# Optimization experiments

Hardware: AMD Instinct MI355X
Metric: run time of the kernel (lower is better)

## Reference

```python
import math
import jax, jax.numpy as jnp
from jax import lax
import numpy as np

D_MODEL = 1024
BATCH = 8
SEQ = 4096
DEPTH = 4

CTX_LEN = 256
GRID_W = 64

N_HEADS = 8
QK_NOPE_DIM = 128
QK_ROPE_DIM = 64
V_HEAD_DIM = 128
Q_LORA_RANK = 256
KV_LORA_RANK = 256
ROPE_BASE = 10000.0
Q_BLOCK = 128
MLA_SCALE = (QK_NOPE_DIM + QK_ROPE_DIM) ** -0.5
MLA_WIDTH = N_HEADS * V_HEAD_DIM

S5_WIDTH = 1024
S5_GROUP = 16
S5_GROUPS = S5_WIDTH // S5_GROUP
S5_STATE = 64
DT_MIN = 1e-3
DT_MAX = 1e-1

D_FF = 2816
FFN_RESIDUAL_WEIGHT = 0.5
N_ADA = 9
EPS = 1e-6

IN_SPLITS = (Q_LORA_RANK, KV_LORA_RANK, QK_ROPE_DIM, S5_WIDTH, D_MODEL)
IN_COLS = Q_LORA_RANK + KV_LORA_RANK + QK_ROPE_DIM + S5_WIDTH + 2 * D_MODEL


def rmsnorm(x, g):
    xf = x.astype(jnp.float32)
    y = xf * lax.rsqrt(jnp.mean(xf * xf, axis=-1, keepdims=True) + EPS)
    return (y * g.astype(jnp.float32)).astype(x.dtype)


def sublayer_in(h, g_pre, mod, s):
    return rmsnorm(h, g_pre) * (1 + mod[:, 3 * s + 1]) + mod[:, 3 * s]


def sublayer_out(h, y, g_post, mod, s, weight):
    return h + weight * mod[:, 3 * s + 2] * rmsnorm(y, g_post)


def swiglu(h, w_gate, w_up, w_down):
    return (jax.nn.silu(h @ w_gate) * (h @ w_up)) @ w_down


def axial_rope_tables(n_tokens):
    rows = n_tokens // GRID_W
    row = jnp.repeat(jnp.arange(rows, dtype=jnp.float32), GRID_W)
    col = jnp.tile(jnp.arange(GRID_W, dtype=jnp.float32), rows)
    n_freq = QK_ROPE_DIM // 4
    inv_freq = ROPE_BASE ** (-jnp.arange(n_freq, dtype=jnp.float32) / n_freq)
    ang_r = row[:, None] * inv_freq
    ang_c = col[:, None] * inv_freq
    ang = jnp.concatenate([ang_r, ang_r, ang_c, ang_c], axis=-1)
    return jnp.cos(ang), jnp.sin(ang)


def rotate_blocks(x):
    xb = x.reshape(x.shape[:-1] + (2, 2, QK_ROPE_DIM // 4))
    rot = jnp.stack([-xb[..., 1, :], xb[..., 0, :]], axis=-2)
    return rot.reshape(x.shape)


def apply_rope(x, cos, sin):
    return x * cos + rotate_blocks(x) * sin


def split_in_proj(z):
    idx = np.cumsum(IN_SPLITS).tolist()
    return jnp.split(z, idx, axis=-1)


def mla_queries(c_q, q_norm, w_uq):
    B, L = c_q.shape[:2]
    q = (rmsnorm(c_q, q_norm) @ w_uq).reshape(B, L, N_HEADS, QK_NOPE_DIM + QK_ROPE_DIM)
    return q[..., :QK_NOPE_DIM], q[..., QK_NOPE_DIM:]


def mla_keys_values(c_kv, kv_norm, w_ukv):
    B, L = c_kv.shape[:2]
    kv = (rmsnorm(c_kv, kv_norm) @ w_ukv).reshape(B, L, N_HEADS, QK_NOPE_DIM + V_HEAD_DIM)
    return kv[..., :QK_NOPE_DIM], kv[..., QK_NOPE_DIM:]


def mla_attend(q_n, q_r, k_n, k_r, v):
    s = jnp.einsum('bqhd,bkhd->bhqk', q_n, k_n) + jnp.einsum('bqhr,bkr->bhqk', q_r, k_r)
    p = jax.nn.softmax(s.astype(jnp.float32) * MLA_SCALE, axis=-1).astype(v.dtype)
    return jnp.einsum('bhqk,bkhd->bqhd', p, v)


def s5_discretise(a_re, a_im, log_dt, b_re, b_im):
    a = lax.complex(a_re.astype(jnp.float32), a_im.astype(jnp.float32))
    dt = jnp.exp(log_dt.astype(jnp.float32))[:, None]
    a_bar = jnp.exp(a * dt)
    b = lax.complex(b_re.astype(jnp.float32), b_im.astype(jnp.float32))
    b_bar = ((a_bar - 1.0) / a)[..., None] * b
    return a_bar, b_bar


def ssm_combine(e1, e2):
    a1, b1 = e1
    a2, b2 = e2
    return a1 * a2, a2 * b1 + b2


def s5_scan(u, a_bar, b_bar, reverse, init):
    L = u.shape[1]
    bu = jnp.einsum('blgc,gnc->blgn', u.astype(jnp.float32).astype(jnp.complex64), b_bar)
    if init is not None:
        first = L - 1 if reverse else 0
        bu = bu.at[:, first].add(a_bar * init)
    a = jnp.broadcast_to(a_bar, (1, L) + a_bar.shape)
    _, xs = lax.associative_scan(ssm_combine, (a, bu), reverse=reverse, axis=1)
    return xs


def s5_readout(xs, c_mat):
    return jnp.einsum('blgn,gcn->blgc', xs, c_mat).real


def s5_bidirectional(u_x, u_c, a_re, a_im, log_dt, b_re, b_im, c_re, c_im, d_skip, need_ctx_out):
    B, L, _ = u_x.shape
    Lc = u_c.shape[1]
    ux = u_x.reshape(B, L, S5_GROUPS, S5_GROUP)
    uc = u_c.reshape(B, Lc, S5_GROUPS, S5_GROUP)
    d32 = d_skip.astype(jnp.float32)
    y_x = d32 * u_x.astype(jnp.float32)
    y_c = d32 * u_c.astype(jnp.float32) if need_ctx_out else None
    for direction in range(2):
        reverse = direction == 1
        a_bar, b_bar = s5_discretise(a_re[direction], a_im[direction], log_dt[direction],
                                     b_re[direction], b_im[direction])
        c_mat = lax.complex(c_re[direction].astype(jnp.float32), c_im[direction].astype(jnp.float32))
        xs_c = s5_scan(uc, a_bar, b_bar, reverse, None)
        s_ctx = xs_c[:, 0] if reverse else xs_c[:, -1]
        xs_x = s5_scan(ux, a_bar, b_bar, reverse, s_ctx)
        y_x = y_x + s5_readout(xs_x, c_mat).reshape(B, L, S5_WIDTH)
        if need_ctx_out:
            y_c = y_c + s5_readout(xs_c, c_mat).reshape(B, Lc, S5_WIDTH)
    y_x = y_x.astype(u_x.dtype)
    if need_ctx_out:
        y_c = y_c.astype(u_c.dtype)
    return y_x, y_c


def s5_glu(y, glu_w, glu_b):
    z = jax.nn.gelu(y)
    return z * jax.nn.sigmoid(z @ glu_w + glu_b)


def token_mixer(h_x, h_c, cos, sin, need_ctx_out, w_in, q_norm, w_uq, kv_norm, w_ukv, w_o_mla,
                a_re, a_im, log_dt, b_re, b_im, c_re, c_im, d_skip, glu_w, glu_b, w_o_s5, w_out):
    B, L, _ = h_x.shape
    Lc = h_c.shape[1]
    cq_x, ckv_x, kr_x, u_x, gm_x, gs_x = split_in_proj(h_x @ w_in)
    cq_c, ckv_c, kr_c, u_c, gm_c, gs_c = split_in_proj(h_c @ w_in)

    qn_x, qr_x = mla_queries(cq_x, q_norm, w_uq)
    qr_x = apply_rope(qr_x, cos[:, None, :], sin[:, None, :])
    kr_x = apply_rope(kr_x, cos, sin)
    kn_x, v_x = mla_keys_values(ckv_x, kv_norm, w_ukv)
    kn_c, v_c = mla_keys_values(ckv_c, kv_norm, w_ukv)
    kn_all = jnp.concatenate([kn_x, kn_c], axis=1)
    kr_all = jnp.concatenate([kr_x, kr_c], axis=1)
    v_all = jnp.concatenate([v_x, v_c], axis=1)
    nb = L // Q_BLOCK

    def to_blocks(t):
        return jnp.moveaxis(t.reshape((B, nb, Q_BLOCK) + t.shape[2:]), 1, 0)

    o_x = lax.map(lambda qb: mla_attend(qb[0], qb[1], kn_all, kr_all, v_all),
                  (to_blocks(qn_x), to_blocks(qr_x)))
    o_x = jnp.moveaxis(o_x, 0, 1).reshape(B, L, MLA_WIDTH)
    y_mla_x = o_x @ w_o_mla

    s_x, s_c = s5_bidirectional(u_x, u_c, a_re, a_im, log_dt, b_re, b_im, c_re, c_im, d_skip, need_ctx_out)
    y_s5_x = s5_glu(s_x, glu_w, glu_b) @ w_o_s5

    y_x = (jax.nn.sigmoid(gm_x) * y_mla_x + jax.nn.sigmoid(gs_x) * y_s5_x) @ w_out
    if not need_ctx_out:
        return y_x, None
    qn_c, qr_c = mla_queries(cq_c, q_norm, w_uq)
    o_c = mla_attend(qn_c, qr_c, kn_c, kr_c, v_c).reshape(B, Lc, MLA_WIDTH)
    y_mla_c = o_c @ w_o_mla
    y_s5_c = s5_glu(s_c, glu_w, glu_b) @ w_o_s5
    y_c = (jax.nn.sigmoid(gm_c) * y_mla_c + jax.nn.sigmoid(gs_c) * y_s5_c) @ w_out
    return y_x, y_c


def setup_inputs(seed: int = 0) -> dict:
    key = jax.random.key(seed)
    ks = jax.random.split(key, 32)
    f32 = jnp.float32

    def nrm(k, shape, scale):
        return jax.random.normal(k, shape, f32) * scale

    def gain(k, shape):
        return 1.0 + 0.05 * jax.random.normal(k, shape, f32)

    ssm_shape = (DEPTH, 2, S5_GROUPS, S5_STATE)
    n_idx = jnp.arange(S5_STATE, dtype=f32)
    a_re = -0.5 + 0.01 * jax.random.normal(ks[14], ssm_shape, f32)
    a_im = jnp.pi * n_idx + 0.01 * jax.random.normal(ks[15], ssm_shape, f32)
    return {
        'x': nrm(ks[0], (BATCH, SEQ, D_MODEL), 1.0),
        'c': nrm(ks[1], (BATCH, D_MODEL), 1.0),
        'ctx': nrm(ks[2], (BATCH, CTX_LEN, D_MODEL), 1.0),
        'c_ctx': nrm(ks[3], (D_MODEL,), 1.0),
        'ada_w': nrm(ks[4], (DEPTH, D_MODEL, N_ADA * D_MODEL), 0.02),
        'ada_b': nrm(ks[5], (DEPTH, N_ADA * D_MODEL), 0.01),
        'norm_pre': gain(ks[6], (DEPTH, 3, D_MODEL)),
        'norm_post': gain(ks[7], (DEPTH, 3, D_MODEL)),
        'ffn_w_gate': nrm(ks[8], (DEPTH, 2, D_MODEL, D_FF), D_MODEL ** -0.5),
        'ffn_w_up': nrm(ks[9], (DEPTH, 2, D_MODEL, D_FF), D_MODEL ** -0.5),
        'ffn_w_down': nrm(ks[10], (DEPTH, 2, D_FF, D_MODEL), D_FF ** -0.5),
        'w_in': nrm(ks[11], (DEPTH, D_MODEL, IN_COLS), D_MODEL ** -0.5),
        'q_norm': gain(ks[12], (DEPTH, Q_LORA_RANK)),
        'w_uq': nrm(ks[13], (DEPTH, Q_LORA_RANK, N_HEADS * (QK_NOPE_DIM + QK_ROPE_DIM)), Q_LORA_RANK ** -0.5),
        'kv_norm': gain(ks[16], (DEPTH, KV_LORA_RANK)),
        'w_ukv': nrm(ks[17], (DEPTH, KV_LORA_RANK, N_HEADS * (QK_NOPE_DIM + V_HEAD_DIM)), KV_LORA_RANK ** -0.5),
        'w_o_mla': nrm(ks[18], (DEPTH, MLA_WIDTH, D_MODEL), MLA_WIDTH ** -0.5),
        's5_a_re': a_re,
        's5_a_im': a_im,
        's5_log_dt': jax.random.uniform(ks[19], (DEPTH, 2, S5_GROUPS), f32,
                                        minval=math.log(DT_MIN), maxval=math.log(DT_MAX)),
        's5_b_re': nrm(ks[20], (DEPTH, 2, S5_GROUPS, S5_STATE, S5_GROUP), (2 * S5_GROUP) ** -0.5),
        's5_b_im': nrm(ks[21], (DEPTH, 2, S5_GROUPS, S5_STATE, S5_GROUP), (2 * S5_GROUP) ** -0.5),
        's5_c_re': nrm(ks[22], (DEPTH, 2, S5_GROUPS, S5_GROUP, S5_STATE), S5_STATE ** -0.5),
        's5_c_im': nrm(ks[23], (DEPTH, 2, S5_GROUPS, S5_GROUP, S5_STATE), S5_STATE ** -0.5),
        's5_d': nrm(ks[24], (DEPTH, S5_WIDTH), 1.0),
        'glu_w': nrm(ks[25], (DEPTH, S5_WIDTH, S5_WIDTH), S5_WIDTH ** -0.5),
        'glu_b': nrm(ks[26], (DEPTH, S5_WIDTH), 0.01),
        'w_o_s5': nrm(ks[27], (DEPTH, S5_WIDTH, D_MODEL), S5_WIDTH ** -0.5),
        'w_out': nrm(ks[28], (DEPTH, D_MODEL, D_MODEL), D_MODEL ** -0.5),
    }


def reference(x, c, ctx, c_ctx, ada_w, ada_b, norm_pre, norm_post, ffn_w_gate, ffn_w_up, ffn_w_down,
              w_in, q_norm, w_uq, kv_norm, w_ukv, w_o_mla, s5_a_re, s5_a_im, s5_log_dt,
              s5_b_re, s5_b_im, s5_c_re, s5_c_im, s5_d, glu_w, glu_b, w_o_s5, w_out):
    B, L, _ = x.shape
    cos, sin = axial_rope_tables(L)
# ... rest of the reference not shown
```

## Files before the change

### kernel.hip

```cpp
#include <hip/hip_runtime.h>
#include <hip/hip_cooperative_groups.h>
#include <cstdio>
#include <cstdint>
namespace cg = cooperative_groups;
#ifndef MK_MULTI
#define MK_MULTI 0
#endif
#ifndef MK_PROBE
#define MK_PROBE 0
#endif
namespace pg8 {
#define PG8_LAS __attribute__((address_space(3)))
typedef unsigned short bf16_t;
typedef short bf16x8 __attribute__((ext_vector_type(8)));
typedef float f32x4 __attribute__((ext_vector_type(4)));
typedef unsigned u32x4 __attribute__((ext_vector_type(4)));
constexpr int BM = 256, BK = 64, HALF = 128, HTB = HALF * BK * 2  , STAGE_BYTES = 8 * HTB, NXCD = 8, WGM = 8;

__host__ __device__ __forceinline__ int lds_byte(int r, int c) { const int st = (r >> 4) * 2 + (c >> 5), rr = r & 15, cc = c & 31, ob = rr * 64 + cc * 2; return st * 1024 + (ob ^ (((ob >> 9) & 1) << 5)); }
__host__ __device__ __forceinline__ void stage_rc(int b, int& R, int& C) { const int st = b / 1024, sb = b % 1024, swz = sb ^ (((sb >> 9) & 1) << 5); R = (st >> 1) * 16 + swz / 64; C = (st & 1) * 32 + (swz % 64) / 2; }
__host__ __device__ __forceinline__ int perm32(int rho) { const int n = rho >> 4, i = rho & 15; return 8 * (i >> 2) + 4 * n + (i & 3); }

struct Unit { int pm, pn; };
struct Gemm { const bf16_t* A; const bf16_t* Bt; int M, N, K, lda; };
// ... 140 lines not shown
constexpr int R_LAT = NB * SEQ, R_CTX = NB * CTXL, R = R_LAT + R_CTX;
constexpr float EPS = 1e-6f;
constexpr int NCH = 34;
constexpr size_t W_GUA = 0, W_DA = W_GUA + (size_t)5632 * 1024, W_GUB = W_DA + (size_t)1024 * 2816, W_DB = W_GUB + (size_t)5632 * 1024,
                 W_IN = W_DB + (size_t)1024 * 2816, W_UQ = W_IN + (size_t)3840 * 1024, W_UKV = W_UQ + (size_t)1536 * 256, W_OMLA = W_UKV + (size_t)2048 * 256,
                 W_GLU = W_OMLA + (size_t)1024 * 1024, W_OS5 = W_GLU + (size_t)1024 * 1024, W_OUT = W_OS5 + (size_t)1024 * 1024, W_END = W_OUT + (size_t)1024 * 1024;
constexpr size_t al256(size_t x) { return (x + 255) & ~(size_t)255; }
constexpr size_t WS_CTL = 0, CTL_BYTES = 16384;
constexpr size_t WS_MOD = WS_CTL + CTL_BYTES;
constexpr size_t WS_ROPE = WS_MOD + al256((size_t)4 * 9 * 9216 * 4);
constexpr size_t WS_YSS = WS_ROPE + al256(64 * 16 * 8);
constexpr size_t WS_CSS = WS_YSS + al256((size_t)R * 16 * 4);
constexpr size_t WS_S5E = WS_CSS + al256((size_t)R * 8 * 4);
constexpr size_t S5_WE_BYTES = (size_t)2 * 64 * 128 * 256 * 2, S5_WY_BYTES = (size_t)64 * 256 * 512 * 2;
constexpr size_t WS_XC = WS_S5E + al256(S5_WE_BYTES + S5_WY_BYTES);
constexpr size_t WS_WL = WS_XC + al256((size_t)R_CTX * DM * 4);
constexpr size_t WS_H = WS_WL + al256(W_END * 2);
constexpr size_t WS_BIG = WS_H + al256((size_t)R * DM * 2);
constexpr size_t B_CQ = 0, B_U = B_CQ + (size_t)R * 768 * 2, B_Q = B_U + (size_t)R * 1024 * 2, B_KV = B_Q + (size_t)R * 1536 * 2, B_SG = B_KV + (size_t)R * 2048 * 2, B_END = B_SG + (size_t)R * 2048 * 2;
constexpr size_t B_ACT = 0, B_Y = (size_t)R * FF * 2;
constexpr size_t B_T = B_Q, B_G = B_KV, B_M = B_U;
static_assert(B_Y >= B_T + (size_t)R * 1024 * 2 && B_Y + (size_t)R * 1024 * 2 <= B_SG, "Y overlay");
constexpr size_t WS_END = WS_BIG + B_END;
constexpr int LDS_BYTES = 272 * 528 + 16384 + 256;

__device__ __forceinline__ float bf2f(unsigned h) { return __uint_as_float(h << 16); }
__device__ __forceinline__ unsigned pk2(float lo, float hi) { return pg8::cvt_pk_bf16(lo, hi); }
__device__ __forceinline__ float sigm(float x) { return __builtin_amdgcn_rcpf(1.f + __builtin_amdgcn_exp2f(-1.4426950408889634f * x)); }
__device__ __forceinline__ float gelu_tanh(float x) { return x * sigm(1.5957691216057308f * (x + 0.044715f * x * x * x)); }
__device__ __forceinline__ void unpack8(const u32x4 w, float (&f)[8]) {
    f[0] = bf2f(w.x & 0xffffu); f[1] = __uint_as_float(w.x & 0xffff0000u); f[2] = bf2f(w.y & 0xffffu); f[3] = __uint_as_float(w.y & 0xffff0000u);
    f[4] = bf2f(w.z & 0xffffu); f[5] = __uint_as_float(w.z & 0xffff0000u); f[6] = bf2f(w.w & 0xffffu); f[7] = __uint_as_float(w.w & 0xffff0000u);
}
__device__ __forceinline__ u32x4 pack8(const float (&f)[8]) { u32x4 w; w.x = pk2(f[0], f[1]); w.y = pk2(f[2], f[3]); w.z = pk2(f[4], f[5]); w.w = pk2(f[6], f[7]); return w; }
__device__ __forceinline__ float wave_sum(float v) {
#pragma unroll
    for (int o = 1; o < 64; o <<= 1) v += __shfl_xor(v, o);
    return v;
}
__device__ __forceinline__ void rope8(float (&v)[8], int row, int wc, int fq, const float* tab) {
    const int t = row & 4095, pos = (wc & 1) ? (t & 63) : (t >> 6);
    const f32x4* tp = (const f32x4*)(tab + (pos * 16 + 8 * (fq & 1)) * 2);
    const f32x4 t0 = tp[0], t1 = tp[1], t2 = tp[2], t3 = tp[3];
    const float cs[8] = {t0[0], t0[2], t1[0], t1[2], t2[0], t2[2], t3[0], t3[2]}, sn[8] = {t0[1], t0[3], t1[1], t1[3], t2[1], t2[3], t3[1], t3[3]};
    const float sgn = (fq < 2) ? -1.f : 1.f;
#pragma unroll
    for (int j = 0; j < 8; ++j) { const float p = __shfl_xor(v[j], 32); v[j] = v[j] * cs[j] + sgn * p * sn[j]; }
// ... 154 lines not shown
        if (!have) { for (int e = tid; e < 9 * 1024; e += 512) { const float v = (e < 8192) ? c[e] : c_ctx[e - 8192]; sc[e] = v * sigm(v); } have = true; }
        __syncthreads();
        const int l = item / 144, j0 = (item % 144) * 64, ks = tid >> 6, jj = tid & 63;
        const float* w = ada_w + ((size_t)l * 1024 + ks * 128) * 9216 + j0 + jj;
        float a[9];
#pragma unroll
        for (int s = 0; s < 9; ++s) a[s] = 0.f;
#pragma unroll 4
        for (int k = 0; k < 128; ++k) { const float wv = w[(size_t)k * 9216];
#pragma unroll
            for (int s = 0; s < 9; ++s) a[s] += sc[s * 1024 + ks * 128 + k] * wv; }
#pragma unroll
        for (int s = 0; s < 9; ++s) red[(ks * 9 + s) * 64 + jj] = a[s];
        __syncthreads();
        for (int e = tid; e < 576; e += 512) { const int s = e >> 6, j = e & 63; float t = 0.f;
#pragma unroll
            for (int q = 0; q < 8; ++q) t += red[(q * 9 + s) * 64 + j];
            MOD[((size_t)l * 9 + s) * 9216 + j0 + j] = t + ada_b[l * 9216 + j0 + j]; }
    }
    __syncthreads();
}

__device__ __forceinline__ void e_phase(const float* xin, const float* ctxin, float* xl, float* xc, const bf16_t* Y, const float* YSS, const float* MOD,
                                        const float* npre, const float* npost, bf16_t* H, int l, int s, int nl, int ns, int gw, int NGW, int lane) {
    for (int row = gw; row < R; row += NGW) {
        const bool lat = row < R_LAT; const int set = lat ? (row >> 12) : 8;
        float* xr = lat ? xl + (size_t)row * DM : xc + (size_t)(row - R_LAT) * DM;
        const float* xs = (s < 0) ? (lat ? xin + (size_t)row * DM : ctxin + (size_t)(row - R_LAT) * DM) : xr;
        f32x4 v[4];
#pragma unroll
        for (int j = 0; j < 4; ++j) v[j] = ((const f32x4*)xs)[lane + 64 * j];
        if (s >= 0) {
            const float part = (lane < 16) ? YSS[row * 16 + lane] : 0.f;
            const float rs = 1.0f / sqrtf(wave_sum(part) * (1.0f / 1024.0f) + EPS);
            const float wgt = (s == 1) ? 1.0f : 0.5f;
            const float* gate = MOD + ((size_t)(l * 9 + set) * 9 + 3 * s + 2) * 1024; const float* gp = npost + (l * 3 + s) * 1024;
#pragma unroll
            for (int j = 0; j < 4; ++j) { const u32x2 yw = ((const u32x2*)(Y + (size_t)row * DM))[lane + 64 * j];
                const f32x4 g4 = ((const f32x4*)gate)[lane + 64 * j], p4 = ((const f32x4*)gp)[lane + 64 * j];
                f32x4 y4; y4[0] = bf2f(yw.x & 0xffffu); y4[1] = __uint_as_float(yw.x & 0xffff0000u); y4[2] = bf2f(yw.y & 0xffffu); y4[3] = __uint_as_float(yw.y & 0xffff0000u);
                v[j] += (wgt * rs) * g4 * y4 * p4; }
        }
#pragma unroll
        for (int j = 0; j < 4; ++j) ((f32x4*)xr)[lane + 64 * j] = v[j];
        if (nl >= 0) {
            float q = 0.f;
#pragma unroll
            for (int j = 0; j < 4; ++j) q += (v[j][0] * v[j][0] + v[j][1] * v[j][1]) + (v[j][2] * v[j][2] + v[j][3] * v[j][3]);
            const float rs2 = 1.0f / sqrtf(wave_sum(q) * (1.0f / 1024.0f) + EPS);
            const float* mb = MOD + ((size_t)(nl * 9 + set) * 9 + 3 * ns) * 1024; const float* gp = npre + (nl * 3 + ns) * 1024;
#pragma unroll
            for (int j = 0; j < 4; ++j) { const f32x4 sh = ((const f32x4*)mb)[lane + 64 * j], sc = ((const f32x4*)(mb + 1024))[lane + 64 * j], p4 = ((const f32x4*)gp)[lane + 64 * j];
                const f32x4 h = v[j] * rs2 * p4 * (1.0f + sc) + sh;
                u32x2 o; o.x = pk2(h[0], h[1]); o.y = pk2(h[2], h[3]); ((u32x2*)(H + (size_t)row * DM))[lane + 64 * j] = o; }
        }
    }
}
struct S5In { const float *a_re, *a_im, *log_dt, *b_re, *b_im, *c_re, *c_im, *dsk; };
// ... 31 lines not shown
        if (k8 < 256) { const int s = k8 >> 4, c0 = k8 & 15;
#pragma unroll
            for (int j = 0; j < 8; ++j) { const int cp = c0 + j; float val = 0.f;
                if (s <= t) val += KL[(((t - s)) * 16 + c) * 16 + cp];
                if (s >= t) val += KL[((16 + (s - t)) * 16 + c) * 16 + cp];
                if (s == t && cp == c) val += P.dsk[l * 1024 + g * 16 + c];
                v[j] = val; } }
        else { const int kk = k8 - 256, d = kk >> 7, im = (kk >> 6) & 1, n0 = kk & 63, jp = (d == 0) ? t + 1 : 16 - t;
#pragma unroll
            for (int j = 0; j < 8; ++j) { const int n = n0 + j; const float wr = AP[((d * 17 + jp) * 64 + n) * 2], wi = AP[((d * 17 + jp) * 64 + n) * 2 + 1], c_r = CC[((d * 16 + c) * 64 + n) * 2], c_i = CC[((d * 16 + c) * 64 + n) * 2 + 1];
                v[j] = im ? -(c_r * wi + c_i * wr) : (c_r * wr - c_i * wi); } }
        *(u32x4*)(WYt + ((size_t)g * 256 + row) * 512 + k8) = pack8(v); }
    for (int e = tid; e < 2 * 128 * 32; e += 512) { const int d = e >> 12, row = (e >> 5) & 127, k8 = (e & 31) * 8, im = row >> 6, n = row & 63, s = k8 >> 4, c0 = k8 & 15, ex = (d == 0) ? 15 - s : s; float v[8];
        const float wr = AP[((d * 17 + ex) * 64 + n) * 2], wi = AP[((d * 17 + ex) * 64 + n) * 2 + 1];
#pragma unroll
        for (int j = 0; j < 8; ++j) { const float b_r = BB[((d * 64 + n) * 16 + c0 + j) * 2], b_i = BB[((d * 64 + n) * 16 + c0 + j) * 2 + 1]; v[j] = im ? (wr * b_i + wi * b_r) : (wr * b_r - wi * b_i); }
        *(u32x4*)(WEt + ((size_t)(d * 64 + g) * 128 + row) * 256 + k8) = pack8(v); }
    __syncthreads();
}
__device__ __forceinline__ int s5_chunk_row(int b, int ch) { return ch < 16 ? R_LAT + b * 256 + 16 * ch : b * 4096 + 16 * (ch - 16); }
__device__ __forceinline__ void s5_main(const S5In& P, int l, const bf16_t* U, const bf16_t* WEt, const bf16_t* WYt, bf16_t* T, LAS unsigned char* lds, int tid) {
    const int lane = tid & 63, w = __builtin_amdgcn_readfirstlane(tid >> 6), fr = lane & 15, q = lane >> 4;
    constexpr int XP = 528;
    LAS unsigned char* XIN = lds; LAS float* ET = (LAS float*)(lds + 272 * XP);
#define S5_LOADA(dst, tile) do { const int row_ = s5_chunk_row(b, 16 * (tile) + fr); const bf16_t* up_ = U + (size_t)(row_ + (q >> 1)) * 1024 + g * 16 + 8 * (q & 1); \
        _Pragma("unroll") for (int kk = 0; kk < 8; ++kk) dst[kk] = *(const bf16x8*)(up_ + (size_t)(2 * kk) * 1024); } while (0)
    for (int item = blockIdx.x; item < 512; item += gridDim.x) {
        const int g = item & 63, b = item >> 6;
#pragma unroll 1
        for (int d = 0; d < 2; ++d) {
            bf16x8 bw[8];
            { const bf16_t* wp = WEt + ((size_t)(d * 64 + g) * 128 + 16 * w + fr) * 256 + 8 * q;
#pragma unroll
              for (int kk = 0; kk < 8; ++kk) bw[kk] = *(const bf16x8*)(wp + 32 * kk); }
            float tr = 1.f, ti = 0.f, xr = 0.f, xi = 0.f;
            if (w == 0) { float cr, ci; s5_abar(P, (l * 2 + d) * 64 + g, lane, tr, ti, cr, ci);
#pragma unroll
                for (int k = 0; k < 4; ++k) { const float n_r = tr * tr - ti * ti, n_i = 2.f * tr * ti; tr = n_r; ti = n_i; } }
            bf16x8 af[8], an[8];
            S5_LOADA(af, 0);
#pragma unroll 1
            for (int i = 0; i < 17; ++i) {
                const int tile = (d == 0 || i == 0) ? i : 17 - i;
                if (i < 16) { const int tn = (d == 0) ? i + 1 : 16 - i; S5_LOADA(an, tn); }
                f32x4 acc = {0.f, 0.f, 0.f, 0.f};
#pragma unroll
                for (int kk = 0; kk < 8; ++kk) acc = __builtin_amdgcn_mfma_f32_16x16x32_bf16(af[kk], bw[kk], acc, 0, 0, 0);
                LAS float* et = ET + (i & 1) * 2048;
#pragma unroll
                for (int r = 0; r < 4; ++r) et[(4 * q + r) * 128 + 16 * w + fr] = acc[r];
                __syncthreads();
                if (w == 0) {
                    float er[16], ei[16];
#pragma unroll
                    for (int c = 0; c < 16; ++c) { er[c] = et[c * 128 + lane]; ei[c] = et[c * 128 + 64 + lane]; }
#pragma unroll
                    for (int cc = 0; cc < 16; ++cc) { const int c = d ? 15 - cc : cc;
                        LAS bf16_t* xp = (LAS bf16_t*)(XIN + (16 * tile + c) * XP) + d * 128;
                        xp[lane] = (bf16_t)(pk2(xr, 0.f) & 0xffffu); xp[64 + lane] = (bf16_t)(pk2(xi, 0.f) & 0xffffu);
                        const float nxr = tr * xr - ti * xi + er[c], nxi = tr * xi + ti * xr + ei[c]; xr = nxr; xi = nxi; }
                }
#pragma unroll
                for (int kk = 0; kk < 8; ++kk) af[kk] = an[kk];
            }
            __syncthreads();
        }
#pragma unroll 1
        for (int nt = 0; nt < 2; ++nt) {
            bf16x8 by[16];
            { const bf16_t* wp = WYt + ((size_t)g * 256 + 32 * w + 16 * nt + fr) * 512 + 8 * q;
#pragma unroll
              for (int kk = 0; kk < 16; ++kk) by[kk] = *(const bf16x8*)(wp + 32 * kk); }
            bf16x8 af[8], an[8];
            S5_LOADA(af, 0);
#pragma unroll 1
            for (int tile = 0; tile < 17; ++tile) {
                if (tile < 16) S5_LOADA(an, tile + 1);
                f32x4 acc = {0.f, 0.f, 0.f, 0.f};
#pragma unroll
                for (int kk = 0; kk < 8; ++kk) acc = __builtin_amdgcn_mfma_f32_16x16x32_bf16(af[kk], by[kk], acc, 0, 0, 0);
                const LAS unsigned char* xq = XIN + (16 * tile + fr) * XP + 16 * q;
#pragma unroll
                for (int kk = 0; kk < 8; ++kk) { const bf16x8 xf = *(const LAS bf16x8*)(xq + 64 * kk); acc = __builtin_amdgcn_mfma_f32_16x16x32_bf16(xf, by[8 + kk], acc, 0, 0, 0); }
                const int t = 2 * w + nt;
#pragma unroll
                for (int r = 0; r < 4; ++r) { const int row = s5_chunk_row(b, 16 * tile + 4 * q + r) + t;
                    T[(size_t)row * 1024 + g * 16 + fr] = (bf16_t)(pk2(gelu_tanh(acc[r]), 0.f) & 0xffffu); }
#pragma unroll
                for (int kk = 0; kk < 8; ++kk) af[kk] = an[kk];
            }
        }
        __syncthreads();
    }
#undef S5_LOADA
}
__device__ __forceinline__ s16x4 vtr(const LAS unsigned char* p) { return __builtin_bit_cast(s16x4, __builtin_amdgcn_ds_read_tr16_b64_v4i16((LAS s16x4*)p)); }
__device__ __forceinline__ void attn_phase(LAS unsigned char* lds, const bf16_t* Q, const bf16_t* KV, const bf16_t* CQ, bf16_t* O, const int tid) {
    const int lane = tid & 63, wid = __builtin_amdgcn_readfirstlane(tid >> 6), r32 = lane & 31, hi = lane >> 5;
    constexpr int KP = 400, VP = 320, BUFB = 64 * KP + 64 * VP;
    const float C = 0.07216878364870322f * 1.4426950408889634f;
    const int kn_row = tid >> 4, kn_ch = tid & 15, kr_row = tid >> 3, kr_ch = tid & 7;
    for (int ui = 0;; ++ui) {
        const int unit = ui * (int)gridDim.x + (int)blockIdx.x; if (unit >= 1024 + 64) break;
        int b, h, qb;
        if (unit < 1024) { const int bh = unit >> 4; qb = unit & 15; b = bh >> 3; h = bh & 7; } else { const int bh = unit - 1024; qb = 16; b = bh >> 3; h = bh & 7; }
        const int qrow0 = (qb < 16) ? b * 4096 + qb * 256 : R_LAT + b * 256;
        const int NT = (qb < 16) ? 68 : 4;
        const bf16_t* qp = Q + (size_t)(qrow0 + wid * 32 + r32) * 1536;
        bf16x8 qf[12];
#pragma unroll
        for (int s = 0; s < 8; ++s) qf[s] = *(const bf16x8*)(qp + h * 128 + 16 * s + 8 * hi);
#pragma unroll
        for (int s = 0; s < 4; ++s) qf[8 + s] = *(const bf16x8*)(qp + 1024 + h * 64 + 16 * s + 8 * hi);
        u32x4 sk0, sk1, skr, sv0, sv1;
#define ATT_KROW(t) ((qb < 16) ? (((t) < 64) ? b * 4096 + (t) * 64 : R_LAT + b * 256 + ((t) - 64) * 64) : R_LAT + b * 256 + (t) * 64)
#define ATT_LOAD(t) do { const int kr0_ = ATT_KROW(t); const bf16_t* kvp_ = KV + (size_t)(kr0_ + kn_row) * 2048 + h * 256 + kn_ch * 8; \
        sk0 = *(const u32x4*)kvp_; sk1 = *(const u32x4*)(kvp_ + 32 * 2048); sv0 = *(const u32x4*)(kvp_ + 128); sv1 = *(const u32x4*)(kvp_ + 128 + 32 * 2048); \
        skr = *(const u32x4*)(CQ + (size_t)(kr0_ + kr_row) * 768 + 512 + kr_ch * 8); } while (0)
#define ATT_STORE(buf) do { LAS unsigned char* kb_ = lds + (buf) * BUFB; LAS unsigned char* vb_ = kb_ + 64 * KP; \
        *(LAS u32x4*)(kb_ + kn_row * KP + kn_ch * 16) = sk0; *(LAS u32x4*)(kb_ + (kn_row + 32) * KP + kn_ch * 16) = sk1; *(LAS u32x4*)(kb_ + kr_row * KP + 256 + kr_ch * 16) = skr; \
        *(LAS u32x4*)(vb_ + kn_row * VP + kn_ch * 16) = sv0; *(LAS u32x4*)(vb_ + (kn_row + 32) * VP + kn_ch * 16) = sv1; } while (0)
        ATT_LOAD(0); ATT_STORE(0);
        __syncthreads();
        float mrun = -1e30f, lrun = 0.f;
        f32x16 o[4];
#pragma unroll
        for (int d = 0; d < 4; ++d)
#pragma unroll
            for (int r = 0; r < 16; ++r) o[d][r] = 0.f;
        for (int t = 0; t < NT; ++t) {
            const int cur = t & 1;
            if (t + 1 < NT) ATT_LOAD(t + 1);
            f32x16 p0, p1;
#pragma unroll
            for (int r = 0; r < 16; ++r) { p0[r] = 0.f; p1[r] = 0.f; }
            { const LAS unsigned char* kb = lds + cur * BUFB + r32 * KP + hi * 16;
#pragma unroll
              for (int s = 0; s < 12; ++s) { const bf16x8 k0 = *(const LAS bf16x8*)(kb + s * 32), k1 = *(const LAS bf16x8*)(kb + 32 * KP + s * 32);
                  p0 = __builtin_amdgcn_mfma_f32_32x32x16_bf16(k0, qf[s], p0, 0, 0, 0); p1 = __builtin_amdgcn_mfma_f32_32x32x16_bf16(k1, qf[s], p1, 0, 0, 0); } }
            float mx = p0[0];
#pragma unroll
            for (int r = 0; r < 16; ++r) { mx = fmaxf(mx, p0[r]); mx = fmaxf(mx, p1[r]); }
            mx = fmaxf(mx, __shfl_xor(mx, 32));
            const float mn = fmaxf(mrun, mx * C), alpha = __builtin_amdgcn_exp2f(mrun - mn); mrun = mn;
            float rsum = 0.f;
#pragma unroll
            for (int r = 0; r < 16; ++r) { p0[r] = __builtin_amdgcn_exp2f(p0[r] * C - mn); p1[r] = __builtin_amdgcn_exp2f(p1[r] * C - mn); rsum += p0[r] + p1[r]; }
            lrun = lrun * alpha + rsum;
#pragma unroll
            for (int d = 0; d < 4; ++d)
#pragma unroll
                for (int r = 0; r < 16; ++r) o[d][r] *= alpha;
            bf16x8 pf[4];
            { u32x4 w;
              w.x = pk2(p0[0], p0[1]); w.y = pk2(p0[2], p0[3]); w.z = pk2(p0[4], p0[5]); w.w = pk2(p0[6], p0[7]); pf[0] = __builtin_bit_cast(bf16x8, w);
              w.x = pk2(p0[8], p0[9]); w.y = pk2(p0[10], p0[11]); w.z = pk2(p0[12], p0[13]); w.w = pk2(p0[14], p0[15]); pf[1] = __builtin_bit_cast(bf16x8, w);
              w.x = pk2(p1[0], p1[1]); w.y = pk2(p1[2], p1[3]); w.z = pk2(p1[4], p1[5]); w.w = pk2(p1[6], p1[7]); pf[2] = __builtin_bit_cast(bf16x8, w);
              w.x = pk2(p1[8], p1[9]); w.y = pk2(p1[10], p1[11]); w.z = pk2(p1[12], p1[13]); w.w = pk2(p1[14], p1[15]); pf[3] = __builtin_bit_cast(bf16x8, w); }
            { const LAS unsigned char* vb = lds + cur * BUFB + 64 * KP + (4 * hi + ((lane & 15) >> 2)) * VP + (16 * ((lane >> 4) & 1) + 4 * (lane & 3)) * 2;
#pragma unroll
              for (int d = 0; d < 4; ++d)
#pragma unroll
                  for (int s = 0; s < 4; ++s) { const s16x4 lo = vtr(vb + s * 16 * VP + d * 64), hh = vtr(vb + s * 16 * VP + 8 * VP + d * 64);
                      const bf16x8 vf = (bf16x8){lo[0], lo[1], lo[2], lo[3], hh[0], hh[1], hh[2], hh[3]};
                      o[d] = __builtin_amdgcn_mfma_f32_32x32x16_bf16(vf, pf[s], o[d], 0, 0, 0); } }
            if (t + 1 < NT) ATT_STORE(cur ^ 1);
            __syncthreads();
        }
        const float inv = 1.0f / (lrun + __shfl_xor(lrun, 32));
        bf16_t* op = O + (size_t)(qrow0 + wid * 32 + r32) * 1024 + h * 128;
#pragma unroll
        for (int d = 0; d < 4; ++d)
#pragma unroll
            for (int i4 = 0; i4 < 4; ++i4) { u32x2 w; w.x = pk2(o[d][4 * i4] * inv, o[d][4 * i4 + 1] * inv); w.y = pk2(o[d][4 * i4 + 2] * inv, o[d][4 * i4 + 3] * inv);
                *(u32x2*)(op + 32 * d + 8 * i4 + 4 * hi) = w; }
    }
#undef ATT_KROW
#undef ATT_LOAD
#undef ATT_STORE
}
#define XB_TMO      128
#define XB_XCNT(j)  (256  + 64 * (j))
#define XB_XSUB(j)  (1280 + 64 * (j))
#define XB_XGEN(j)  (2304 + 64 * (j))
#define XB_TOP      3328
#define XB_TOPGEN   3392
#define XCD_BAR_WORDS 3456
#define XB_SPIN_CAP (1u << 18)
// ... 66 lines not shown
    LAS unsigned char* lds = (LAS unsigned char*)lds_raw;
    const int G = gridDim.x, NGW = G * 8;
    volatile LAS unsigned* xst = (volatile LAS unsigned*)(lds + LDS_BYTES - 64);
    if (threadIdx.x < 2) xst[threadIdx.x] = 0u;
    __syncthreads();
    XcdBarrier xbar; xbar.bar = (unsigned*)(a.ws + WS_CTL); xbar.x = 0; xbar.st = xst;
    if (a.ph_hi - a.ph_lo > 1) xbar = xcd_barrier_post((unsigned*)(a.ws + WS_CTL), xst);
    WPtrs WP{a.in[8], a.in[9], a.in[10], a.in[11], a.in[12], a.in[13], a.in[14], a.in[15], a.in[16], a.in[25], a.in[27], a.in[28]};
    S5In SP{a.in[17], a.in[18], a.in[19], a.in[20], a.in[21], a.in[22], a.in[23], a.in[24]};
#pragma unroll 1
    for (int step = a.ph_lo; step < a.ph_hi; ++step) {
        int tid = threadIdx.x; asm volatile("" : "+v"(tid));
        const int lane = tid & 63, wave = __builtin_amdgcn_readfirstlane(tid >> 6), gw = blockIdx.x * 8 + wave;
        unsigned char* ws = a.ws; asm volatile("" : "+s"(ws));
        DERIVE_PTRS
        int l = 0, p = -1;
        if (step >= 2) { l = (step - 2) / 14; p = (step - 2) % 14; }
        if (step == 0) mods_phase(a.in[1], a.in[3], a.in[4], a.in[5], MOD, ROPE, lds, tid);
        if (step == 0 || (p == 13 && l < DEPTH - 1)) conv_layer(WP, step == 0 ? 0 : l + 1, WL, lds, gw, NGW, wave, lane);
        if (p == 2 && blockIdx.x < 64) s5_prep(SP, l, blockIdx.x, WEt, WYt, lds, tid);
        if (step == 1 || p == 2 || p == 10 || p == 13) {
            int s, nl, ns;
            if (step == 1) { s = -1; nl = 0; ns = 0; } else if (p == 2) { s = 0; nl = l; ns = 1; } else if (p == 10) { s = 1; nl = l; ns = 2; } else { s = 2; nl = (l < DEPTH - 1) ? l + 1 : -1; ns = 0; }
            e_phase(a.in[0], a.in[2], a.out, XC, Y, YSS, MOD, a.in[6], a.in[7], H, l, s, nl, ns, gw, NGW, lane);
        }
        if (p == 0 || p == 1 || p == 3 || p == 4 || p == 7 || p == 8 || p == 9 || p == 11 || p == 12) {
            const int ng = (p == 4 || p == 8) ? 2 : 1;
#pragma unroll 1
            for (int gi = 0; gi < ng; ++gi) {
                pg8::Gemm g; Epi E; E.o0 = nullptr; E.o1 = nullptr; E.o2 = nullptr; E.i0 = nullptr; E.i1 = nullptr; E.ss = nullptr; E.css = CSS; E.bias = nullptr; E.rope = ROPE; E.mode = 0;
                g.M = R;
                if (p == 0 || p == 11) { g.A = H; g.Bt = WL + (p == 0 ? W_GUA : W_GUB); g.N = 5632; g.K = 1024; g.lda = 1024; E.mode = 0; E.o0 = ACT; }
                else if (p == 1 || p == 12) { g.A = ACT; g.Bt = WL + (p == 1 ? W_DA : W_DB); g.N = 1024; g.K = FF; g.lda = FF; E.mode = 1; E.o0 = Y; E.ss = YSS; }
                else if (p == 3) { g.A = H; g.Bt = WL + W_IN; g.N = 3840; g.K = 1024; g.lda = 1024; E.mode = 2; E.o0 = CQ; E.o1 = U; E.o2 = SG; E.ss = CSS; }
                else if (p == 4 && gi == 0) { g.A = CQ; g.Bt = WL + W_UQ; g.N = 1536; g.K = 256; g.lda = 768; E.mode = 3; E.o0 = Qb; }
                else if (p == 4) { g.A = CQ + 256; g.Bt = WL + W_UKV; g.N = 2048; g.K = 256; g.lda = 768; E.mode = 4; E.o0 = KVb; }
                else if (p == 7) { g.A = T; g.Bt = WL + W_GLU; g.N = 1024; g.K = 1024; g.lda = 1024; E.mode = 5; E.o0 = Gb; E.i0 = T; E.bias = a.in[26] + l * 1024; }
                else if (p == 8 && gi == 0) { g.A = Ob; g.Bt = WL + W_OMLA; g.N = 1024; g.K = 1024; g.lda = 1024; E.mode = 6; E.o0 = Mb; E.i0 = SG; }
                else if (p == 8) { g.A = Gb; g.Bt = WL + W_OS5; g.N = 1024; g.K = 1024; g.lda = 1024; E.mode = 7; E.o0 = Mb; E.i0 = Mb; E.i1 = SG + 1024; }
                else { g.A = Mb; g.Bt = WL + W_OUT; g.N = 1024; g.K = 1024; g.lda = 1024; E.mode = 1; E.o0 = Y; E.ss = YSS; }
                pg8::StaticOrder S; S.init(R, g.N, G, (int)blockIdx.x);
                pg8::gemm_phase<Epi, pg8::StaticOrder, true, true>(lds, g, S, E, tid);
#if MK_PROBE == 3
                if (p == 0 || p == 11) { __syncthreads(); pg8::gemm_phase<Epi, pg8::StaticOrder, true, true>(lds, g, S, E, tid); }
#endif
            }
        }
        if (p == 5) {
#pragma unroll 1
            for (int rep = 0; rep < (MK_PROBE == 1 ? 2 : 1); ++rep) attn_phase(lds, Qb, KVb, CQ, Ob, tid); }
        if (p == 6) {
#pragma unroll 1
            for (int rep = 0; rep < (MK_PROBE == 2 ? 2 : 1); ++rep) s5_main(SP, l, U, WEt, WYt, T, lds, tid); }
        if (step + 1 < a.ph_hi) {
            if (step == a.ph_lo) grid.sync(); else xcd_barrier(xbar);
#if MK_PROBE == 4
            xcd_barrier(xbar); xcd_barrier(xbar);
#endif
        }
    }
}

extern "C" void kernel_launch(void* const* d_in, const int* in_sizes, int n_in, void* d_out, int out_size, void* d_ws, size_t ws_size, hipStream_t stream) {
    static int grid = 0;
    if (grid == 0) {
        if (n_in != 29 || out_size != R_LAT * DM || ws_size < WS_END) { fprintf(stderr, "kernel_launch: unexpected problem (n_in %d out %d ws %zu need %zu)\n", n_in, out_size, ws_size, (size_t)WS_END); grid = -1; return; }
        int dev = 0, cus = 0, per_cu = 0;
        if (hipGetDevice(&dev) != hipSuccess || hipDeviceGetAttribute(&cus, hipDeviceAttributeMultiprocessorCount, dev) != hipSuccess) { grid = -1; return; }
        if (hipFuncSetAttribute((const void*)mk_fwd, hipFuncAttributeMaxDynamicSharedMemorySize, LDS_BYTES) != hipSuccess) { fprintf(stderr, "kernel_launch: hipFuncSetAttribute failed\n"); grid = -1; return; }
        if (hipOccupancyMaxActiveBlocksPerMultiprocessor(&per_cu, (const void*)mk_fwd, 512, LDS_BYTES) != hipSuccess || per_cu < 1) { fprintf(stderr, "kernel_launch: occupancy query says %d\n", per_cu); per_cu = 1; }
        (void)hipGetLastError();
        grid = cus * 1;
    }
// ... 16 lines not shown
```

Before: 14.24 ms.

## Skip dead context work in last layer, lazy softmax rescale, LDS-staged S5 loads

In the final layer, the GEMMs, elementwise phases and attention units that only produce context-stream outputs are limited to latent rows, since the reference drops the context update there. Attention now rescales the running max and output accumulators only when some lane's max grows by more than a threshold, and raises wave priority around the MFMA blocks. The S5 scan and output loops stage U tiles through a small LDS buffer with a register prefetch pipeline instead of holding two full register fragment sets, which adds extra barriers. A probe hook that reruns the elementwise phase is added.

New measurement: 13.40 ms. -5.9%, faster.

```diff
diff --git a/kernel.hip b/kernel.hip
--- a/kernel.hip
+++ b/kernel.hip
@@ -186,7 +186,7 @@
 constexpr size_t B_T = B_Q, B_G = B_KV, B_M = B_U;
 static_assert(B_Y >= B_T + (size_t)R * 1024 * 2 && B_Y + (size_t)R * 1024 * 2 <= B_SG, "Y overlay");
 constexpr size_t WS_END = WS_BIG + B_END;
-constexpr int LDS_BYTES = 272 * 528 + 16384 + 256;
+constexpr int LDS_BYTES = 272 * 528 + 8192 + 16 * 528 + 256;
 
 __device__ __forceinline__ float bf2f(unsigned h) { return __uint_as_float(h << 16); }
 __device__ __forceinline__ unsigned pk2(float lo, float hi) { return pg8::cvt_pk_bf16(lo, hi); }
@@ -387,8 +387,8 @@
 }
 
 __device__ __forceinline__ void e_phase(const float* xin, const float* ctxin, float* xl, float* xc, const bf16_t* Y, const float* YSS, const float* MOD,
-                                        const float* npre, const float* npost, bf16_t* H, int l, int s, int nl, int ns, int gw, int NGW, int lane) {
-    for (int row = gw; row < R; row += NGW) {
+                                        const float* npre, const float* npost, bf16_t* H, int l, int s, int nl, int ns, int gw, int NGW, int lane, float wmul, int nrows) {
+    for (int row = gw; row < nrows; row += NGW) {
         const bool lat = row < R_LAT; const int set = lat ? (row >> 12) : 8;
         float* xr = lat ? xl + (size_t)row * DM : xc + (size_t)(row - R_LAT) * DM;
         const float* xs = (s < 0) ? (lat ? xin + (size_t)row * DM : ctxin + (size_t)(row - R_LAT) * DM) : xr;
@@ -398,7 +398,7 @@
         if (s >= 0) {
             const float part = (lane < 16) ? YSS[row * 16 + lane] : 0.f;
             const float rs = 1.0f / sqrtf(wave_sum(part) * (1.0f / 1024.0f) + EPS);
-            const float wgt = (s == 1) ? 1.0f : 0.5f;
+            const float wgt = ((s == 1) ? 1.0f : 0.5f) * wmul;
             const float* gate = MOD + ((size_t)(l * 9 + set) * 9 + 3 * s + 2) * 1024; const float* gp = npost + (l * 3 + s) * 1024;
 #pragma unroll
             for (int j = 0; j < 4; ++j) { const u32x2 yw = ((const u32x2*)(Y + (size_t)row * DM))[lane + 64 * j];
@@ -476,9 +476,11 @@
 __device__ __forceinline__ void s5_main(const S5In& P, int l, const bf16_t* U, const bf16_t* WEt, const bf16_t* WYt, bf16_t* T, LAS unsigned char* lds, int tid) {
     const int lane = tid & 63, w = __builtin_amdgcn_readfirstlane(tid >> 6), fr = lane & 15, q = lane >> 4;
     constexpr int XP = 528;
-    LAS unsigned char* XIN = lds; LAS float* ET = (LAS float*)(lds + 272 * XP);
-#define S5_LOADA(dst, tile) do { const int row_ = s5_chunk_row(b, 16 * (tile) + fr); const bf16_t* up_ = U + (size_t)(row_ + (q >> 1)) * 1024 + g * 16 + 8 * (q & 1); \
-        _Pragma("unroll") for (int kk = 0; kk < 8; ++kk) dst[kk] = *(const bf16x8*)(up_ + (size_t)(2 * kk) * 1024); } while (0)
+    LAS unsigned char* XIN = lds; LAS float* ET = (LAS float*)(lds + 272 * XP); LAS unsigned char* UC = lds + 272 * XP + 8192;
+    const int uc_chunk = tid >> 5, uc_piece = tid & 31;
+    LAS u32x4* uc_dst = (LAS u32x4*)(UC + uc_chunk * XP + uc_piece * 16);
+    const LAS unsigned char* uc_a = UC + fr * XP + 16 * q;
+#define S5_GLOAD(tile) (*(const u32x4*)(U + (size_t)(s5_chunk_row(b, 16 * (tile) + uc_chunk) + (uc_piece >> 1)) * 1024 + g * 16 + 8 * (uc_piece & 1)))
     for (int item = blockIdx.x; item < 512; item += gridDim.x) {
         const int g = item & 63, b = item >> 6;
 #pragma unroll 1
@@ -491,33 +493,33 @@
             if (w == 0) { float cr, ci; s5_abar(P, (l * 2 + d) * 64 + g, lane, tr, ti, cr, ci);
 #pragma unroll
                 for (int k = 0; k < 4; ++k) { const float n_r = tr * tr - ti * ti, n_i = 2.f * tr * ti; tr = n_r; ti = n_i; } }
-            bf16x8 af[8], an[8];
-            S5_LOADA(af, 0);
+#define S5_TILE(i) (((d == 0) || (i) == 0) ? (i) : 17 - (i))
+            u32x4 u0 = S5_GLOAD(S5_TILE(0)), u1 = S5_GLOAD(S5_TILE(1));
+            *uc_dst = u0; u0 = u1; u1 = S5_GLOAD(S5_TILE(2));
+            __syncthreads();
 #pragma unroll 1
             for (int i = 0; i < 17; ++i) {
-                const int tile = (d == 0 || i == 0) ? i : 17 - i;
-                if (i < 16) { const int tn = (d == 0) ? i + 1 : 16 - i; S5_LOADA(an, tn); }
+                const int tile = S5_TILE(i);
                 f32x4 acc = {0.f, 0.f, 0.f, 0.f};
 #pragma unroll
-                for (int kk = 0; kk < 8; ++kk) acc = __builtin_amdgcn_mfma_f32_16x16x32_bf16(af[kk], bw[kk], acc, 0, 0, 0);
-                LAS float* et = ET + (i & 1) * 2048;
-#pragma unroll
-                for (int r = 0; r < 4; ++r) et[(4 * q + r) * 128 + 16 * w + fr] = acc[r];
+                for (int kk = 0; kk < 8; ++kk) { const bf16x8 af = *(const LAS bf16x8*)(uc_a + 64 * kk); acc = __builtin_amdgcn_mfma_f32_16x16x32_bf16(af, bw[kk], acc, 0, 0, 0); }
+#pragma unroll
+                for (int r = 0; r < 4; ++r) ET[(4 * q + r) * 128 + 16 * w + fr] = acc[r];
                 __syncthreads();
+                if (i < 16) { *uc_dst = u0; u0 = u1; if (i + 3 <= 16) u1 = S5_GLOAD(S5_TILE(i + 3)); }
                 if (w == 0) {
                     float er[16], ei[16];
 #pragma unroll
-                    for (int c = 0; c < 16; ++c) { er[c] = et[c * 128 + lane]; ei[c] = et[c * 128 + 64 + lane]; }
+                    for (int c = 0; c < 16; ++c) { er[c] = ET[c * 128 + lane]; ei[c] = ET[c * 128 + 64 + lane]; }
 #pragma unroll
                     for (int cc = 0; cc < 16; ++cc) { const int c = d ? 15 - cc : cc;
                         LAS bf16_t* xp = (LAS bf16_t*)(XIN + (16 * tile + c) * XP) + d * 128;
                         xp[lane] = (bf16_t)(pk2(xr, 0.f) & 0xffffu); xp[64 + lane] = (bf16_t)(pk2(xi, 0.f) & 0xffffu);
                         const float nxr = tr * xr - ti * xi + er[c], nxi = tr * xi + ti * xr + ei[c]; xr = nxr; xi = nxi; }
                 }
-#pragma unroll
-                for (int kk = 0; kk < 8; ++kk) af[kk] = an[kk];
+                __syncthreads();
             }
-            __syncthreads();
+#undef S5_TILE
         }
 #pragma unroll 1
         for (int nt = 0; nt < 2; ++nt) {
@@ -525,14 +527,14 @@
             { const bf16_t* wp = WYt + ((size_t)g * 256 + 32 * w + 16 * nt + fr) * 512 + 8 * q;
 #pragma unroll
               for (int kk = 0; kk < 16; ++kk) by[kk] = *(const bf16x8*)(wp + 32 * kk); }
-            bf16x8 af[8], an[8];
-            S5_LOADA(af, 0);
+            u32x4 u0 = S5_GLOAD(0), u1 = S5_GLOAD(1);
+            *uc_dst = u0; u0 = u1; u1 = S5_GLOAD(2);
+            __syncthreads();
 #pragma unroll 1
             for (int tile = 0; tile < 17; ++tile) {
-                if (tile < 16) S5_LOADA(an, tile + 1);
                 f32x4 acc = {0.f, 0.f, 0.f, 0.f};
 #pragma unroll
-                for (int kk = 0; kk < 8; ++kk) acc = __builtin_amdgcn_mfma_f32_16x16x32_bf16(af[kk], by[kk], acc, 0, 0, 0);
+                for (int kk = 0; kk < 8; ++kk) { const bf16x8 af = *(const LAS bf16x8*)(uc_a + 64 * kk); acc = __builtin_amdgcn_mfma_f32_16x16x32_bf16(af, by[kk], acc, 0, 0, 0); }
                 const LAS unsigned char* xq = XIN + (16 * tile + fr) * XP + 16 * q;
 #pragma unroll
                 for (int kk = 0; kk < 8; ++kk) { const bf16x8 xf = *(const LAS bf16x8*)(xq + 64 * kk); acc = __builtin_amdgcn_mfma_f32_16x16x32_bf16(xf, by[8 + kk], acc, 0, 0, 0); }
@@ -540,22 +542,22 @@
 #pragma unroll
                 for (int r = 0; r < 4; ++r) { const int row = s5_chunk_row(b, 16 * tile + 4 * q + r) + t;
                     T[(size_t)row * 1024 + g * 16 + fr] = (bf16_t)(pk2(gelu_tanh(acc[r]), 0.f) & 0xffffu); }
-#pragma unroll
-                for (int kk = 0; kk < 8; ++kk) af[kk] = an[kk];
+                __syncthreads();
+                if (tile < 16) { *uc_dst = u0; u0 = u1; if (tile + 3 <= 16) u1 = S5_GLOAD(tile + 3); }
+                __syncthreads();
             }
         }
-        __syncthreads();
-    }
-#undef S5_LOADA
+    }
+#undef S5_GLOAD
 }
 __device__ __forceinline__ s16x4 vtr(const LAS unsigned char* p) { return __builtin_bit_cast(s16x4, __builtin_amdgcn_ds_read_tr16_b64_v4i16((LAS s16x4*)p)); }
-__device__ __forceinline__ void attn_phase(LAS unsigned char* lds, const bf16_t* Q, const bf16_t* KV, const bf16_t* CQ, bf16_t* O, const int tid) {
+__device__ __forceinline__ void attn_phase(LAS unsigned char* lds, const bf16_t* Q, const bf16_t* KV, const bf16_t* CQ, bf16_t* O, const int tid, const int nunits) {
     const int lane = tid & 63, wid = __builtin_amdgcn_readfirstlane(tid >> 6), r32 = lane & 31, hi = lane >> 5;
     constexpr int KP = 400, VP = 320, BUFB = 64 * KP + 64 * VP;
     const float C = 0.07216878364870322f * 1.4426950408889634f;
     const int kn_row = tid >> 4, kn_ch = tid & 15, kr_row = tid >> 3, kr_ch = tid & 7;
     for (int ui = 0;; ++ui) {
-        const int unit = ui * (int)gridDim.x + (int)blockIdx.x; if (unit >= 1024 + 64) break;
+        const int unit = ui * (int)gridDim.x + (int)blockIdx.x; if (unit >= nunits) break;
         int b, h, qb;
         if (unit < 1024) { const int bh = unit >> 4; qb = unit & 15; b = bh >> 3; h = bh & 7; } else { const int bh = unit - 1024; qb = 16; b = bh >> 3; h = bh & 7; }
         const int qrow0 = (qb < 16) ? b * 4096 + qb * 256 : R_LAT + b * 256;
@@ -588,29 +590,34 @@
             f32x16 p0, p1;
 #pragma unroll
             for (int r = 0; r < 16; ++r) { p0[r] = 0.f; p1[r] = 0.f; }
+            __builtin_amdgcn_s_setprio(1);
             { const LAS unsigned char* kb = lds + cur * BUFB + r32 * KP + hi * 16;
 #pragma unroll
               for (int s = 0; s < 12; ++s) { const bf16x8 k0 = *(const LAS bf16x8*)(kb + s * 32), k1 = *(const LAS bf16x8*)(kb + 32 * KP + s * 32);
                   p0 = __builtin_amdgcn_mfma_f32_32x32x16_bf16(k0, qf[s], p0, 0, 0, 0); p1 = __builtin_amdgcn_mfma_f32_32x32x16_bf16(k1, qf[s], p1, 0, 0, 0); } }
+            __builtin_amdgcn_s_setprio(0);
             float mx = p0[0];
 #pragma unroll
             for (int r = 0; r < 16; ++r) { mx = fmaxf(mx, p0[r]); mx = fmaxf(mx, p1[r]); }
-            mx = fmaxf(mx, __shfl_xor(mx, 32));
-            const float mn = fmaxf(mrun, mx * C), alpha = __builtin_amdgcn_exp2f(mrun - mn); mrun = mn;
+            mx = fmaxf(mx, __shfl_xor(mx, 32)) * C;
+            if (__any(mx > mrun + 8.0f)) {
+                const float mn = fmaxf(mrun, mx), alpha = __builtin_amdgcn_exp2f(mrun - mn); mrun = mn; lrun *= alpha;
+#pragma unroll
+                for (int d = 0; d < 4; ++d)
+#pragma unroll
+                    for (int r = 0; r < 16; ++r) o[d][r] *= alpha;
+            }
             float rsum = 0.f;
 #pragma unroll
-            for (int r = 0; r < 16; ++r) { p0[r] = __builtin_amdgcn_exp2f(p0[r] * C - mn); p1[r] = __builtin_amdgcn_exp2f(p1[r] * C - mn); rsum += p0[r] + p1[r]; }
-            lrun = lrun * alpha + rsum;
-#pragma unroll
-            for (int d = 0; d < 4; ++d)
-#pragma unroll
-                for (int r = 0; r < 16; ++r) o[d][r] *= alpha;
+            for (int r = 0; r < 16; ++r) { p0[r] = __builtin_amdgcn_exp2f(p0[r] * C - mrun); p1[r] = __builtin_amdgcn_exp2f(p1[r] * C - mrun); rsum += p0[r] + p1[r]; }
+            lrun += rsum;
             bf16x8 pf[4];
             { u32x4 w;
               w.x = pk2(p0[0], p0[1]); w.y = pk2(p0[2], p0[3]); w.z = pk2(p0[4], p0[5]); w.w = pk2(p0[6], p0[7]); pf[0] = __builtin_bit_cast(bf16x8, w);
               w.x = pk2(p0[8], p0[9]); w.y = pk2(p0[10], p0[11]); w.z = pk2(p0[12], p0[13]); w.w = pk2(p0[14], p0[15]); pf[1] = __builtin_bit_cast(bf16x8, w);
               w.x = pk2(p1[0], p1[1]); w.y = pk2(p1[2], p1[3]); w.z = pk2(p1[4], p1[5]); w.w = pk2(p1[6], p1[7]); pf[2] = __builtin_bit_cast(bf16x8, w);
               w.x = pk2(p1[8], p1[9]); w.y = pk2(p1[10], p1[11]); w.z = pk2(p1[12], p1[13]); w.w = pk2(p1[14], p1[15]); pf[3] = __builtin_bit_cast(bf16x8, w); }
+            __builtin_amdgcn_s_setprio(1);
             { const LAS unsigned char* vb = lds + cur * BUFB + 64 * KP + (4 * hi + ((lane & 15) >> 2)) * VP + (16 * ((lane >> 4) & 1) + 4 * (lane & 3)) * 2;
 #pragma unroll
               for (int d = 0; d < 4; ++d)
@@ -618,6 +625,7 @@
                   for (int s = 0; s < 4; ++s) { const s16x4 lo = vtr(vb + s * 16 * VP + d * 64), hh = vtr(vb + s * 16 * VP + 8 * VP + d * 64);
                       const bf16x8 vf = (bf16x8){lo[0], lo[1], lo[2], lo[3], hh[0], hh[1], hh[2], hh[3]};
                       o[d] = __builtin_amdgcn_mfma_f32_32x32x16_bf16(vf, pf[s], o[d], 0, 0, 0); } }
+            __builtin_amdgcn_s_setprio(0);
             if (t + 1 < NT) ATT_STORE(cur ^ 1);
             __syncthreads();
         }
@@ -730,7 +738,10 @@
         if (step == 1 || p == 2 || p == 10 || p == 13) {
             int s, nl, ns;
             if (step == 1) { s = -1; nl = 0; ns = 0; } else if (p == 2) { s = 0; nl = l; ns = 1; } else if (p == 10) { s = 1; nl = l; ns = 2; } else { s = 2; nl = (l < DEPTH - 1) ? l + 1 : -1; ns = 0; }
-            e_phase(a.in[0], a.in[2], a.out, XC, Y, YSS, MOD, a.in[6], a.in[7], H, l, s, nl, ns, gw, NGW, lane);
+            e_phase(a.in[0], a.in[2], a.out, XC, Y, YSS, MOD, a.in[6], a.in[7], H, l, s, nl, ns, gw, NGW, lane, 1.0f, (l == DEPTH - 1 && p >= 10) ? R_LAT : R);
+#if MK_PROBE == 5
+            if (s >= 0) { __syncthreads(); e_phase(a.in[0], a.in[2], a.out, XC, Y, YSS, MOD, a.in[6], a.in[7], H, l, s, nl, ns, gw, NGW, lane, 0.0f, R); }
+#endif
         }
         if (p == 0 || p == 1 || p == 3 || p == 4 || p == 7 || p == 8 || p == 9 || p == 11 || p == 12) {
             const int ng = (p == 4 || p == 8) ? 2 : 1;
@@ -747,7 +758,8 @@
                 else if (p == 8 && gi == 0) { g.A = Ob; g.Bt = WL + W_OMLA; g.N = 1024; g.K = 1024; g.lda = 1024; E.mode = 6; E.o0 = Mb; E.i0 = SG; }
                 else if (p == 8) { g.A = Gb; g.Bt = WL + W_OS5; g.N = 1024; g.K = 1024; g.lda = 1024; E.mode = 7; E.o0 = Mb; E.i0 = Mb; E.i1 = SG + 1024; }
                 else { g.A = Mb; g.Bt = WL + W_OUT; g.N = 1024; g.K = 1024; g.lda = 1024; E.mode = 1; E.o0 = Y; E.ss = YSS; }
-                pg8::StaticOrder S; S.init(R, g.N, G, (int)blockIdx.x);
+                const int Mrows = (l == DEPTH - 1 && (p >= 7 || (p == 4 && gi == 0))) ? R_LAT : R;
+                pg8::StaticOrder S; S.init(Mrows, g.N, G, (int)blockIdx.x);
                 pg8::gemm_phase<Epi, pg8::StaticOrder, true, true>(lds, g, S, E, tid);
 #if MK_PROBE == 3
                 if (p == 0 || p == 11) { __syncthreads(); pg8::gemm_phase<Epi, pg8::StaticOrder, true, true>(lds, g, S, E, tid); }
@@ -756,7 +768,7 @@
         }
         if (p == 5) {
 #pragma unroll 1
-            for (int rep = 0; rep < (MK_PROBE == 1 ? 2 : 1); ++rep) attn_phase(lds, Qb, KVb, CQ, Ob, tid); }
+            for (int rep = 0; rep < (MK_PROBE == 1 ? 2 : 1); ++rep) attn_phase(lds, Qb, KVb, CQ, Ob, tid, (l == DEPTH - 1) ? 1024 : 1024 + 64); }
         if (p == 6) {
 #pragma unroll 1
             for (int rep = 0; rep < (MK_PROBE == 2 ? 2 : 1); ++rep) s5_main(SP, l, U, WEt, WYt, T, lds, tid); }
```
